# Optimization experiments

Hardware: AMD Instinct MI355X
Metric: run time of the kernel (lower is better)

Reference implementation:

```python
import math
import jax
import jax.numpy as jnp
from jax import lax

D_MODEL = 1024
BATCH = 8
SEQ = 2048
DEPTH = 2

GRID_W = 64
CTX_LEN = 256
N_MIXERS = 2
N_MLA = (DEPTH + 1) // 2
N_HYENA = DEPTH // 2

MLA_HEADS = 16
QK_NOPE = 64
QK_ROPE = 32
QK_DIM = QK_NOPE + QK_ROPE
V_HEAD = 64
Q_LORA = 512
KV_LORA = 256
ROPE_THETA = 10000.0
Q_BLOCK = 128

HY_BANDS = 16
HY_POS_DIM = 1 + 2 * HY_BANDS
HY_FILTER_HIDDEN = 64
HY_DECAY_SLOW = math.log(100.0) / 1.5
HY_DECAY_FAST = math.log(100.0) / 0.3
HY_FILTER_INIT = 0.02

D_FF = 2816

EPS = 1e-6
F32 = jnp.float32


def rmsnorm(x, g):
    xf = x.astype(F32)
    y = xf * lax.rsqrt(jnp.mean(xf * xf, axis=-1, keepdims=True) + EPS)
    return (y * g.astype(F32)).astype(x.dtype)


def modulate(h, shift, scale):
    return h * (1 + scale) + shift


def dwconv3(x, w, b):
    xp = jnp.pad(x, ((0, 0), (1, 1), (0, 0)))
    return xp[:, :-2] * w[0] + xp[:, 1:-1] * w[1] + xp[:, 2:] * w[2] + b


def axial_rope_tables(rows):
    row = jnp.repeat(jnp.arange(rows, dtype=F32), GRID_W)
    col = jnp.tile(jnp.arange(GRID_W, dtype=F32), rows)
    half = QK_ROPE // 2
    inv_freq = ROPE_THETA ** (-jnp.arange(0, half, 2, dtype=F32) / half)
    ang_r = row[:, None] * inv_freq
    ang_c = col[:, None] * inv_freq
    ang = jnp.concatenate([ang_r, ang_r, ang_c, ang_c], axis=-1)
    return jnp.cos(ang), jnp.sin(ang)


def apply_axial_rope(x, cos, sin):
    q = QK_ROPE // 4
    xf = x.astype(F32)
    rot = jnp.concatenate([-xf[..., q:2 * q], xf[..., :q], -xf[..., 3 * q:], xf[..., 2 * q:3 * q]], axis=-1)
    return (xf * cos + rot * sin).astype(x.dtype)


def mla_queries(h, w_dq, g_q, w_uq, cos, sin):
    B, L, _ = h.shape
    cq = rmsnorm(h @ w_dq, g_q)
    q = (cq @ w_uq).reshape(B, L, MLA_HEADS, QK_DIM)
    q_nope, q_pe = q[..., :QK_NOPE], q[..., QK_NOPE:]
    if cos is not None:
        q_pe = apply_axial_rope(q_pe, cos[None, :, None, :], sin[None, :, None, :])
    return jnp.concatenate([q_nope, q_pe], axis=-1)


def mla_keys_values(h, w_dkv, g_kv, w_uk, w_uv, cos, sin):
    B, L, _ = h.shape
    kv = h @ w_dkv
    ckv = rmsnorm(kv[..., :KV_LORA], g_kv)
    k_pe = kv[..., KV_LORA:]
    if cos is not None:
        k_pe = apply_axial_rope(k_pe, cos[None], sin[None])
    k_nope = (ckv @ w_uk).reshape(B, L, MLA_HEADS, QK_NOPE)
    v = (ckv @ w_uv).reshape(B, L, MLA_HEADS, V_HEAD)
    k_pe = jnp.broadcast_to(k_pe[:, :, None, :], (B, L, MLA_HEADS, QK_ROPE))
    return jnp.concatenate([k_nope, k_pe], axis=-1), v


def block_attention(q, k, v):
    B, Lq, H, dk = q.shape
    nblk = Lq // Q_BLOCK
    scale = 1.0 / math.sqrt(dk)
    qb = q.reshape(B, nblk, Q_BLOCK, H, dk).transpose(1, 0, 2, 3, 4)

    def one_block(qblk):
        s = jnp.einsum('bqhd,bkhd->bhqk', qblk, k).astype(F32) * scale
        p = jax.nn.softmax(s, axis=-1).astype(v.dtype)
        return jnp.einsum('bhqk,bkhd->bqhd', p, v)

    o = lax.map(one_block, qb)
    return o.transpose(1, 0, 2, 3, 4).reshape(B, Lq, H * v.shape[-1])


def hyena_pos_features(L):
    t = jnp.linspace(0.0, 1.0, L, dtype=F32)
    w = 2.0 * math.pi * jnp.arange(L, dtype=F32) / L
    f = jnp.linspace(1e-4, HY_BANDS - 1, HY_BANDS, dtype=F32)
    z = jnp.concatenate([t[:, None], jnp.cos(w[:, None] * f), -jnp.sin(w[:, None] * f)], axis=-1)
    return t, z


def hyena_filters(L, f_w1, f_b1, f_freq1, f_w2, f_b2, f_freq2, f_w3, decay):
    t, z = hyena_pos_features(L)
    h = jnp.sin(f_freq1.astype(F32) * (z @ f_w1.astype(F32) + f_b1.astype(F32)))
    h = jnp.sin(f_freq2.astype(F32) * (h @ f_w2.astype(F32) + f_b2.astype(F32)))
    h = h @ f_w3.astype(F32)
    window = jnp.exp(-t[:, None] * jnp.abs(decay.astype(F32))[None, :])
    d = h.shape[1] // 2
    return h[:, :d] * window, h[:, d:] * window


def two_sided_fftconv(u, h_fwd, h_bwd):
    L = u.shape[1]
    filt = jnp.concatenate([h_fwd, jnp.zeros((1, h_fwd.shape[1]), F32), h_bwd[1:][::-1]], axis=0)
    filt_f = jnp.fft.rfft(filt, n=2 * L, axis=0)
    u_f = jnp.fft.rfft(u.astype(F32), n=2 * L, axis=1)
    y = jnp.fft.irfft(u_f * filt_f[None], n=2 * L, axis=1)[:, :L]
    return y.astype(u.dtype)


def hyena_mixer(u, w_in, b_in, conv_w, conv_b, f_w1, f_b1, f_freq1, f_w2, f_b2, f_freq2, f_w3, decay, d_bias, w_out, b_out):
    L = u.shape[1]
    z = dwconv3(u @ w_in + b_in, conv_w, conv_b)
    x1, x2, v = jnp.split(z, 3, axis=-1)
    h_fwd, h_bwd = hyena_filters(L, f_w1, f_b1, f_freq1, f_w2, f_b2, f_freq2, f_w3, decay)
    v = v * x2
    y = (two_sided_fftconv(v, h_fwd, h_bwd) + v * d_bias) * x1
    return y @ w_out + b_out


def conv_ffn(h, w_up, conv_w, conv_b, w_down):
    z = dwconv3(h @ w_up, conv_w, conv_b)
    a, g = jnp.split(z, 2, axis=-1)
    return (jax.nn.silu(g) * a) @ w_down


def setup_inputs(seed: int = 0) -> dict:
    key = jax.random.key(seed)
    ks = jax.random.split(key, 40)
    D = D_MODEL

    def nrm(i, shape, scale):
        return jax.random.normal(ks[i], shape, F32) * scale

    def gain(i, shape):
        return 1.0 + nrm(i, shape, 0.05)

    decay_base = jnp.linspace(HY_DECAY_SLOW, HY_DECAY_FAST, D, dtype=F32)
    return {
        'x': nrm(0, (BATCH, SEQ, D), 1.0),
        'c': nrm(1, (BATCH, D), 1.0),
        'ctx': nrm(2, (BATCH, CTX_LEN, D), 1.0),
        'c_ctx': nrm(3, (D,), 1.0),
        'mod_w': nrm(4, (DEPTH, D, 6 * D), D ** -0.5),
        'mod_b': nrm(5, (DEPTH, 6 * D), 0.02),
        'norm_mix_g': gain(6, (DEPTH, D)),
        'norm_ffn_g': gain(7, (DEPTH, D)),
        'mla_w_dq': nrm(8, (N_MLA, D, Q_LORA), D ** -0.5),
        'mla_g_q': gain(9, (N_MLA, Q_LORA)),
        'mla_w_uq': nrm(10, (N_MLA, Q_LORA, MLA_HEADS * QK_DIM), Q_LORA ** -0.5),
        'mla_w_dkv': nrm(11, (N_MLA, D, KV_LORA + QK_ROPE), D ** -0.5),
        'mla_g_kv': gain(12, (N_MLA, KV_LORA)),
        'mla_w_uk': nrm(13, (N_MLA, KV_LORA, MLA_HEADS * QK_NOPE), KV_LORA ** -0.5),
        'mla_w_uv': nrm(14, (N_MLA, KV_LORA, MLA_HEADS * V_HEAD), KV_LORA ** -0.5),
        'mla_w_o': nrm(15, (N_MLA, MLA_HEADS * V_HEAD, D), (MLA_HEADS * V_HEAD) ** -0.5),
        'hy_w_in': nrm(16, (N_HYENA, D, 3 * D), D ** -0.5),
        'hy_b_in': nrm(17, (N_HYENA, 3 * D), 0.02),
        'hy_conv_w': nrm(18, (N_HYENA, 3, 3 * D), 3 ** -0.5),
        'hy_conv_b': nrm(19, (N_HYENA, 3 * D), 0.02),
        'hy_f_w1': nrm(20, (N_HYENA, HY_POS_DIM, HY_FILTER_HIDDEN), HY_POS_DIM ** -0.5),
        'hy_f_b1': nrm(21, (N_HYENA, HY_FILTER_HIDDEN), 0.1),
        'hy_f_freq1': gain(22, (N_HYENA, HY_FILTER_HIDDEN)),
        'hy_f_w2': nrm(23, (N_HYENA, HY_FILTER_HIDDEN, HY_FILTER_HIDDEN), HY_FILTER_HIDDEN ** -0.5),
        'hy_f_b2': nrm(24, (N_HYENA, HY_FILTER_HIDDEN), 0.1),
        'hy_f_freq2': gain(25, (N_HYENA, HY_FILTER_HIDDEN)),
        'hy_f_w3': nrm(26, (N_HYENA, HY_FILTER_HIDDEN, 2 * D), HY_FILTER_INIT),
        'hy_decay': decay_base[None, :] * (1.0 + nrm(27, (N_HYENA, D), 0.05)),
        'hy_d_bias': nrm(28, (N_HYENA, D), 1.0),
        'hy_w_out': nrm(29, (N_HYENA, D, D), D ** -0.5),
        'hy_b_out': nrm(30, (N_HYENA, D), 0.02),
        'ffn_w_up': nrm(31, (DEPTH, D, 2 * D_FF), D ** -0.5),
        'ffn_conv_w': nrm(32, (DEPTH, 3, 2 * D_FF), 3 ** -0.5),
        'ffn_conv_b': nrm(33, (DEPTH, 2 * D_FF), 0.02),
        'ffn_w_down': nrm(34, (DEPTH, D_FF, D), D_FF ** -0.5),
        'final_g': gain(35, (D,)),
    }


def reference(x, c, ctx, c_ctx, mod_w, mod_b, norm_mix_g, norm_ffn_g,
              mla_w_dq, mla_g_q, mla_w_uq, mla_w_dkv, mla_g_kv, mla_w_uk, mla_w_uv, mla_w_o,
              hy_w_in, hy_b_in, hy_conv_w, hy_conv_b, hy_f_w1, hy_f_b1, hy_f_freq1, hy_f_w2, hy_f_b2,
              hy_f_freq2, hy_f_w3, hy_decay, hy_d_bias, hy_w_out, hy_b_out,
              ffn_w_up, ffn_conv_w, ffn_conv_b, ffn_w_down, final_g):
    L = x.shape[1]
    ROWS = L // GRID_W
    cos, sin = axial_rope_tables(ROWS)
    silu_c = jax.nn.silu(c)
    silu_cc = jax.nn.silu(c_ctx)
    h_ctx = ctx
    for i in range(DEPTH):
        last = i == DEPTH - 1
        j = i // N_MIXERS
        mod_x = silu_c @ mod_w[i] + mod_b[i]
        mod_c = silu_cc @ mod_w[i] + mod_b[i]
        sh1, sc1, g1, sh2, sc2, g2 = [m[:, None, :] for m in jnp.split(mod_x, 6, axis=-1)]
        csh1, csc1, cg1, csh2, csc2, cg2 = jnp.split(mod_c, 6, axis=-1)
        hx = modulate(rmsnorm(x, norm_mix_g[i]), sh1, sc1)
        if i % N_MIXERS == 0:
            hc = modulate(rmsnorm(h_ctx, norm_mix_g[i]), csh1, csc1)
            qx = mla_queries(hx, mla_w_dq[j], mla_g_q[j], mla_w_uq[j], cos, sin)
            kx, vx = mla_keys_values(hx, mla_w_dkv[j], mla_g_kv[j], mla_w_uk[j], mla_w_uv[j], cos, sin)
            kc, vc = mla_keys_values(hc, mla_w_dkv[j], mla_g_kv[j], mla_w_uk[j], mla_w_uv[j], None, None)
            ox = block_attention(qx, jnp.concatenate([kc, kx], axis=1), jnp.concatenate([vc, vx], axis=1))
            x = x + g1 * (ox @ mla_w_o[j])
            if not last:
                qc = mla_queries(hc, mla_w_dq[j], mla_g_q[j], mla_w_uq[j], None, None)
                oc = block_attention(qc, kc, vc)
                h_ctx = h_ctx + cg1 * (oc @ mla_w_o[j])
        else:
            hy = (hy_w_in[j], hy_b_in[j], hy_conv_w[j], hy_conv_b[j], hy_f_w1[j], hy_f_b1[j], hy_f_freq1[j],
                  hy_f_w2[j], hy_f_b2[j], hy_f_freq2[j], hy_f_w3[j], hy_decay[j], hy_d_bias[j],
                  hy_w_out[j], hy_b_out[j])
            x = x + g1 * hyena_mixer(hx, *hy)
            if not last:
                hc = modulate(rmsnorm(h_ctx, norm_mix_g[i]), csh1, csc1)
                h_ctx = h_ctx + cg1 * hyena_mixer(hc, *hy)
        ffn = (ffn_w_up[i], ffn_conv_w[i], ffn_conv_b[i], ffn_w_down[i])
        x = x + g2 * conv_ffn(modulate(rmsnorm(x, norm_ffn_g[i]), sh2, sc2), *ffn)
        if not last:
            h_ctx = h_ctx + cg2 * conv_ffn(modulate(rmsnorm(h_ctx, norm_ffn_g[i]), csh2, csc2), *ffn)
    return rmsnorm(x, final_g)
```

## Files before the change

kernel.hip:

```cpp
#include <hip/hip_runtime.h>
#include <hip/hip_cooperative_groups.h>
#include <cstdio>
namespace cg = cooperative_groups;

typedef unsigned short bf16_t;
typedef short bf16x8 __attribute__((ext_vector_type(8)));
typedef float f32x4 __attribute__((ext_vector_type(4)));
typedef float f32x16 __attribute__((ext_vector_type(16)));

#define LDS_BYTES 163840
#define HALF_LDS 81920
#define NPHASE 19

struct P {
  const float *x, *c, *ctx, *c_ctx, *mod_w, *mod_b, *norm_mix_g, *norm_ffn_g;
  const float *w_dq, *g_q, *w_uq, *w_dkv, *g_kv, *w_uk, *w_uv, *w_o;
  const float *hy_w_in, *hy_b_in, *hy_conv_w, *hy_conv_b, *f_w1, *f_b1, *f_freq1, *f_w2, *f_b2, *f_freq2, *f_w3, *hy_decay, *hy_d_bias, *hy_w_out, *hy_b_out;
  const float *ffn_w_up, *ffn_conv_w, *ffn_conv_b, *ffn_w_down, *final_g;
  float* X;
  bf16_t *wt_dq, *wt_dkv, *wt_uq, *wt_uk, *wt_uv, *wt_o, *wt_hin, *wt_hout, *wt_up0, *wt_up1, *wt_dn0, *wt_dn1;
  float *modv, *rq, *rkv, *modp;
  unsigned* bar;
  bf16_t *wt_f3, *h2bf;
  bf16_t *Rf, *kpe, *hxc, *cq, *kv, *Q, *Kn, *Vt, *act, *x1h, *vvT, *Yp;
// ... 165 lines not shown
      acc[0] += s0[0] * w[u]; acc[1] += s0[1] * w[u]; acc[2] += s0[2] * w[u]; acc[3] += s0[3] * w[u];
      acc[4] += s1[0] * w[u]; acc[5] += s1[1] * w[u]; acc[6] += s1[2] * w[u]; acc[7] += s1[3] * w[u];
      acc[8] += s2 * w[u];
    }
  }
#pragma unroll
  for (int r = 0; r < 9; ++r) red[(kg * 9 + r) * 64 + (tid & 63)] = acc[r];
  __syncthreads();
  for (int o = tid; o < 9 * 64; o += 256) {
    const int r = o >> 6, cl = o & 63;
    const float sm = red[(0 * 9 + r) * 64 + cl] + red[(1 * 9 + r) * 64 + cl] + red[(2 * 9 + r) * 64 + cl] + red[(3 * 9 + r) * 64 + cl];
    p.modp[(size_t)ks * 110592 + (size_t)(layer * 9 + r) * 6144 + cb * 64 + cl] = sm;
  }
  __syncthreads();
}

__device__ __forceinline__ void prep_filter(CP& p, char* smem, int it) {
  const int tid = get_tid();
  float* z = (float*)smem;
  float* h1 = z + 8 * 33;
  float* h2 = h1 + 8 * 64;
  const int t0 = it * 8;
  for (int idx = tid; idx < 8 * 33; idx += 256) {
    const int pp = idx / 33, i = idx - pp * 33;
    const int t = t0 + pp;
    float v;
    if (i == 0) v = (float)t * (1.0f / 2047.0f);
    else {
      const int k = (i - 1) & 15;
      const float w = (6.283185307179586f * (float)t) / 2048.0f;
      const float f = 1e-4f + (float)k * ((15.0f - 1e-4f) / 15.0f);
      const float a = w * f;
      v = (i <= 16) ? __cosf(a) : -__sinf(a);
    }
    z[idx] = v;
  }
  __syncthreads();
  for (int idx = tid; idx < 8 * 64; idx += 256) {
    const int pp = idx >> 6, j = idx & 63;
    float s = p.f_b1[j];
#pragma unroll
    for (int i = 0; i < 33; ++i) s += z[pp * 33 + i] * p.f_w1[i * 64 + j];
    h1[idx] = __sinf(p.f_freq1[j] * s);
  }
  __syncthreads();
  for (int idx = tid; idx < 8 * 64; idx += 256) {
    const int pp = idx >> 6, j = idx & 63;
    float s = p.f_b2[j];
#pragma unroll 16
    for (int i = 0; i < 64; ++i) s += h1[pp * 64 + i] * p.f_w2[i * 64 + j];
    h2[idx] = __sinf(p.f_freq2[j] * s);
  }
  __syncthreads();
  for (int idx = tid; idx < 8 * 64; idx += 256) p.h2bf[(size_t)t0 * 64 + idx] = f2bf(h2[idx]);
  __syncthreads();
}

__device__ __forceinline__ void phase_prep(CP& p, char* smem) {
  const int total = 768 + 256 + 6064;
  for (int it = get_bid(); it < total; it += VGRID) {
    if (it < 768) prep_modvec(p, smem, it);
    else if (it < 1024) prep_filter(p, smem, it - 768);
    else prep_weight_tile(p, smem, it - 1024);
  }
}

template <bool PART>
__device__ __forceinline__ void normmod_row2(const float* __restrict__ src, const float* __restrict__ g, const float* __restrict__ sh, const float* __restrict__ sc, bf16_t* __restrict__ dst, int lane, const float* __restrict__ bsh = nullptr) {
  f32x4 v[2][4]; float ss0 = 0.f, ss1 = 0.f;
#pragma unroll
  for (int i = 0; i < 4; ++i) { v[0][i] = *(const f32x4*)(src + lane * 4 + 256 * i); v[1][i] = *(const f32x4*)(src + 1024 + lane * 4 + 256 * i); }
#pragma unroll
  for (int i = 0; i < 4; ++i) {
    ss0 += v[0][i][0] * v[0][i][0] + v[0][i][1] * v[0][i][1] + v[0][i][2] * v[0][i][2] + v[0][i][3] * v[0][i][3];
    ss1 += v[1][i][0] * v[1][i][0] + v[1][i][1] * v[1][i][1] + v[1][i][2] * v[1][i][2] + v[1][i][3] * v[1][i][3];
  }
  ss0 = wave_sum(ss0); ss1 = wave_sum(ss1);
  const float r0 = rsqrtf(ss0 * (1.0f / 1024.0f) + 1e-6f), r1 = rsqrtf(ss1 * (1.0f / 1024.0f) + 1e-6f);
#pragma unroll
  for (int i = 0; i < 4; ++i) {
    const int k = lane * 4 + 256 * i;
    const f32x4 g4 = *(const f32x4*)(g + k);
    f32x4 s4 = *(const f32x4*)(sh + k), c4 = *(const f32x4*)(sc + k);
    if (PART) {
#pragma unroll
      for (int q = 1; q < 4; ++q) { s4 += *(const f32x4*)(sh + (size_t)q * 110592 + k); c4 += *(const f32x4*)(sc + (size_t)q * 110592 + k); }
      s4 += *(const f32x4*)(bsh + k); c4 += *(const f32x4*)(bsh + 1024 + k);
    }
    float y[4], z[4];
#pragma unroll
    for (int j = 0; j < 4; ++j) { const float gm = g4[j] * (1.f + c4[j]); y[j] = (v[0][i][j] * r0) * gm + s4[j]; z[j] = (v[1][i][j] * r1) * gm + s4[j]; }
    uint2 u; u.x = pack2(y[0], y[1]); u.y = pack2(y[2], y[3]);
    *(uint2*)(dst + k) = u;
    u.x = pack2(z[0], z[1]); u.y = pack2(z[2], z[3]);
    *(uint2*)(dst + 1024 + k) = u;
  }
}

__device__ __forceinline__ void phase_normmod_kv(CP& p) {
  const int lane = get_tid() & 63, wv = get_tid() >> 6;
  const float* g = p.norm_mix_g;
  for (int idx = get_bid() * 256 + get_tid(); idx < 110592; idx += VGRID * 256) {
    const int lr = idx / 6144; const int n = idx - lr * 6144; const int layer = lr / 9;
    p.modv[idx] = p.modp[idx] + p.modp[110592 + idx] + p.modp[2 * 110592 + idx] + p.modp[3 * 110592 + idx] + p.mod_b[layer * 6144 + n];
  }
  for (int r = (get_bid() * 4 + wv) * 2; r < 18432; r += VGRID * 8) {
    const int b = r / 2304, pp = r - b * 2304;
    const float* src; const float* mv;
    if (pp < 256) { src = p.ctx + ((size_t)b * 256 + pp) * 1024; mv = p.modp + (size_t)8 * 6144; }
    else { src = p.x + ((size_t)b * 2048 + pp - 256) * 1024; mv = p.modp + (size_t)b * 6144; }
    normmod_row2<true>(src, g, mv, mv + 1024, p.hxc + (size_t)r * 1024, lane, p.mod_b);
  }
}
__device__ __forceinline__ void phase_normmod_x(CP& p, const float* g, int layer, int chunk) {
  const int lane = get_tid() & 63, wv = get_tid() >> 6;
  for (int r = (get_bid() * 4 + wv) * 2; r < 16384; r += VGRID * 8) {
    const int b = r >> 11;
    const float* mv = p.modv + (size_t)(layer * 9 + b) * 6144 + chunk * 1024;
    normmod_row2<false>(p.X + (size_t)r * 1024, g, mv, mv + 1024, p.hxc + (size_t)r * 1024, lane);
  }
}
__device__ __forceinline__ void phase_final_norm(CP& p) {
  const int lane = get_tid() & 63, wv = get_tid() >> 6;
  for (int r = get_bid() * 4 + wv; r < 16384; r += VGRID * 4) {
    float* row = p.X + (size_t)r * 1024;
    f32x4 v[4]; float ss = 0.f;
#pragma unroll
    for (int i = 0; i < 4; ++i) { v[i] = *(const f32x4*)(row + lane * 4 + 256 * i); ss += v[i][0] * v[i][0] + v[i][1] * v[i][1] + v[i][2] * v[i][2] + v[i][3] * v[i][3]; }
    ss = wave_sum(ss);
    const float rr = rsqrtf(ss * (1.0f / 1024.0f) + 1e-6f);
#pragma unroll
    for (int i = 0; i < 4; ++i) {
      const int k = lane * 4 + 256 * i;
      const f32x4 g4 = *(const f32x4*)(p.final_g + k);
      f32x4 o; o[0] = v[i][0] * rr * g4[0]; o[1] = v[i][1] * rr * g4[1]; o[2] = v[i][2] * rr * g4[2]; o[3] = v[i][3] * rr * g4[3];
      *(f32x4*)(row + k) = o;
    }
  }
}

__device__ __forceinline__ void phase_rowstat(CP& p) {
  const int lane = get_tid() & 63, wv = get_tid() >> 6;
  for (int r = get_bid() * 4 + wv; r < 18432; r += VGRID * 4) {
    const int b = r / 2304, pp = r - b * 2304;
    const bf16_t* kvr = p.kv + (size_t)r * 288;
    {
      const uint2 u = *(const uint2*)(kvr + lane * 4);
      const float a0 = bf2f((bf16_t)(u.x & 0xffff)), a1 = bf2f((bf16_t)(u.x >> 16)), a2 = bf2f((bf16_t)(u.y & 0xffff)), a3 = bf2f((bf16_t)(u.y >> 16));
      float ss = a0 * a0 + a1 * a1 + a2 * a2 + a3 * a3;
      ss = wave_sum(ss);
      if (lane == 0) p.rkv[r] = rsqrtf(ss * (1.0f / 256.0f) + 1e-6f);
    }
    {
      const int i = lane & 31;
      const float xv = bf2f(kvr[256 + i]);
      const float ov = __shfl_xor(xv, 8);
      float res = xv;
      if (pp >= 256) {
        const int t = pp - 256;
        const int quarter = i >> 3, idx = i & 7;
        const float pos = (quarter < 2) ? (float)(t >> 6) : (float)(t & 63);
        const float inv = exp2f(-(float)idx * (13.287712379549449f / 8.0f));
        const float ang = pos * inv;
        const float cs = __cosf(ang), sn = __sinf(ang);
        res = xv * cs + ((quarter & 1) ? ov : -ov) * sn;
      }
      if (lane < 32) p.kpe[(size_t)r * 32 + i] = f2bf(res);
    }
    if (pp >= 256) {
      const int xr = b * 2048 + pp - 256;
      const uint4 u = *(const uint4*)(p.cq + (size_t)xr * 512 + lane * 8);
      const unsigned uu[4] = {u.x, u.y, u.z, u.w};
      float ss = 0.f;
#pragma unroll
      for (int j = 0; j < 4; ++j) { const float a = bf2f((bf16_t)(uu[j] & 0xffff)), bb = bf2f((bf16_t)(uu[j] >> 16)); ss += a * a + bb * bb; }
      ss = wave_sum(ss);
      if (lane == 0) p.rq[xr] = rsqrtf(ss * (1.0f / 512.0f) + 1e-6f);
    }
  }
}

struct EpiStore {
  static constexpr int KIND = 0;
  bf16_t* out; int ld; int ostride; const float* rs;
  __device__ __forceinline__ void c4(int g, int rig, int col, f32x4 v) const {
    const size_t row = (size_t)g * ostride + rig;
    const float s = rs ? rs[row] : 1.f;
    uint2 u; u.x = pack2(v[0] * s, v[1] * s); u.y = pack2(v[2] * s, v[3] * s);
    *(uint2*)(out + row * ld + col) = u;
  }
};
struct EpiVt {
  static constexpr int KIND = 1;
  bf16_t* out; const float* rs;
  __device__ __forceinline__ void r4(int g, int rig, int col, f32x4 v) const {
    const size_t row = (size_t)g * 2304 + rig;
    const f32x4 s = *(const f32x4*)(rs + row);
    uint2 u; u.x = pack2(v[0] * s[0], v[1] * s[1]); u.y = pack2(v[2] * s[2], v[3] * s[3]);
    *(uint2*)(out + ((size_t)g * 1024 + col) * 2304 + rig) = u;
  }
};
struct EpiFilt {
  static constexpr int KIND = 1;
  bf16_t* Rf; const float* decay;
  __device__ __forceinline__ void r4(int g, int rig, int col, f32x4 v) const {
    const int c = col & 1023; const bool bwd = col >= 1024;
    const float dec = fabsf(decay[c]);
    bf16_t* rp = Rf + (size_t)c * 4096;
#pragma unroll
    for (int j = 0; j < 4; ++j) {
      const int t = rig + j;
      const float val = v[j] * __expf(-(float)t * (1.0f / 2047.0f) * dec);
      if (!bwd) rp[2048 - t] = f2bf(val);
      else if (t > 0) rp[2048 + t] = f2bf(val);
      else rp[0] = 0;
    }
  }
};
struct EpiResid {
  static constexpr int KIND = 0;
  float* X; const float* base; const float* gate; const float* bias;
  __device__ __forceinline__ void c4(int g, int rig, int col, f32x4 v) const {
    const size_t o = ((size_t)g * 2048 + rig) * 1024 + col;
    const f32x4 bs = *(const f32x4*)(base + o);
    const f32x4 gt = *(const f32x4*)(gate + (size_t)g * 6144 + col);
    f32x4 bi = {0.f, 0.f, 0.f, 0.f};
    if (bias) bi = *(const f32x4*)(bias + col);
    f32x4 r;
#pragma unroll
    for (int j = 0; j < 4; ++j) r[j] = bs[j] + gt[j] * (v[j] + bi[j]);
    *(f32x4*)(X + o) = r;
  }
};
template <int MODE>
struct EpiConv {
  static constexpr int KIND = 2;
  const float* cw; const float* cb; int NC; const float* pre_bias;
  bf16_t* o0; bf16_t* o1;
  __device__ __forceinline__ int norig(int nt, int cl) const {
    if (MODE == 0) return (cl >> 6) * 2816 + nt * 64 + (cl & 63);
    if (nt < 8) return nt * 128 + cl;
    return 1024 + (cl >> 6) * 1024 + (nt - 8) * 64 + (cl & 63);
  }
  __device__ __forceinline__ void finish(const float* Z, int g, int rig0, int nt) const {
    const int tid = get_tid();
    if (MODE == 0 || nt < 8) {
      const int f = tid & 63, q = tid >> 6;
      const int p0 = 1 + 32 * q, p1 = (p0 + 32 < 127) ? p0 + 32 : 127;
      if (MODE == 0) {
        const int na = norig(nt, f), ng = norig(nt, 64 + f);
        const float a0 = cw[na], a1 = cw[NC + na], a2 = cw[2 * NC + na], ab = cb[na];
        const float g0 = cw[ng], g1 = cw[NC + ng], g2 = cw[2 * NC + ng], gb = cb[ng];
        float am = Z[(p0 - 1) * 132 + f], ac = Z[p0 * 132 + f], gm = Z[(p0 - 1) * 132 + 64 + f], gc = Z[p0 * 132 + 64 + f];
#pragma unroll 2
        for (int pl = p0; pl < p1; ++pl) {
          const float an = Z[(pl + 1) * 132 + f], gn = Z[(pl + 1) * 132 + 64 + f];
          const int pos = rig0 + pl;
          if (pos < 2048) {
            const float av = a0 * am + a1 * ac + a2 * an + ab;
            const float gv = g0 * gm + g1 * gc + g2 * gn + gb;
            o0[((size_t)g * 2048 + pos) * 2816 + nt * 64 + f] = f2bf(av * gv / (1.f + __expf(-gv)));
          }
          am = ac; ac = an; gm = gc; gc = gn;
        }
      } else {
#pragma unroll
        for (int fh = 0; fh < 2; ++fh) {
          const int cl = fh * 64 + f;
          const int na = norig(nt, cl);
          const float a0 = cw[na], a1 = cw[NC + na], a2 = cw[2 * NC + na], ab = cb[na];
          float am = Z[(p0 - 1) * 132 + cl], ac = Z[p0 * 132 + cl];
#pragma unroll 2
          for (int pl = p0; pl < p1; ++pl) {
            const float an = Z[(pl + 1) * 132 + cl];
            const int pos = rig0 + pl;
            if (pos < 2048) o0[((size_t)g * 2048 + pos) * 1024 + nt * 128 + cl] = f2bf(a0 * am + a1 * ac + a2 * an + ab);
            am = ac; ac = an;
          }
        }
      }
    } else {
      const int pl = tid & 127, fh = tid >> 7;
      const int pos = rig0 + pl;
      if (pl >= 1 && pl <= 126 && pos < 2048) {
        const int fb = nt - 8;
#pragma unroll 2
        for (int f = fh * 32; f < fh * 32 + 32; ++f) {
          const int na = norig(nt, f), nb = norig(nt, 64 + f);
          const float va = cw[na] * Z[(pl - 1) * 132 + f] + cw[NC + na] * Z[pl * 132 + f] + cw[2 * NC + na] * Z[(pl + 1) * 132 + f] + cb[na];
          const float vb = cw[nb] * Z[(pl - 1) * 132 + 64 + f] + cw[NC + nb] * Z[pl * 132 + 64 + f] + cw[2 * NC + nb] * Z[(pl + 1) * 132 + 64 + f] + cb[nb];
          o1[(size_t)(fb * 64 + f) * 16384 + g * 2048 + pos] = f2bf(va * vb);
        }
      }
    }
  }
};

#define GLDS16(gp, lp) __builtin_amdgcn_global_load_lds((const unsigned*)(gp), (__attribute__((address_space(3))) unsigned*)(lp), 16, 0, 0)

template <bool SWAP, class Epi>
__device__ __forceinline__ void gemm_job(char* smem, const bf16_t* __restrict__ A, int lda, const bf16_t* __restrict__ Bt, int K, int N,
                                         int tpg, int a_gstride, int a_goff, int step, int halo, int grows, int MTS, int voff, int vid0, int grid, const Epi& epi) {
  const int tid = get_tid512(), lane = tid & 63, wid = tid >> 6, wr = wid >> 1, wc = wid & 1, fr = lane & 15, fq = lane >> 4;
  const int NT = (N + 255) >> 8, MT = MTS >> 1, ntiles = MT * NT, nk = K >> 5;
  const int full = MT >> 3;
  int v = vid0;
  if (v < voff) v += ((voff - v + grid - 1) / grid) * grid;
  const int rdoff = ((fq ^ ((0x78 >> (((fr >> 2) & 3) * 2)) & 3)) << 4);
  for (; v < voff + ntiles; v += grid) {
    const int w = v - voff;
    int mt, nt;
    if (w < full * 8 * NT) { const int sr = w / (8 * NT), rem = w - sr * 8 * NT; nt = rem >> 3; mt = sr * 8 + (rem & 7); }
    else { const int w2 = w - full * 8 * NT, rl = MT - full * 8; nt = w2 / rl; mt = full * 8 + (w2 - nt * rl); }
    unsigned ap[2], bp[2];
#pragma unroll
    for (int i = 0; i < 2; ++i) {
      const int b = tid * 16 + i * 8192;
      const int r = b >> 6;
      const int cs = (b & 63) >> 4;
      const int c = ((cs ^ ((0x78 >> (((r >> 2) & 3) * 2)) & 3)) << 3);
      const int sub = 2 * mt + (r >> 7);
      const int g = sub / tpg, ti = sub - g * tpg;
      int rig = ti * step - halo + (r & 127); rig = rig < 0 ? 0 : (rig > grows - 1 ? grows - 1 : rig);
      ap[i] = (unsigned)((g * a_gstride + a_goff + rig) * lda + c);
      int br = nt * 256 + r; br = br > N - 1 ? N - 1 : br;
      bp[i] = (unsigned)(br * K + c);
    }
    f32x4 acc[4][8];
#pragma unroll
    for (int m = 0; m < 4; ++m)
#pragma unroll
      for (int n = 0; n < 8; ++n) acc[m][n] = (f32x4){0.f, 0.f, 0.f, 0.f};
#pragma unroll
    for (int st = 0; st < 3; ++st) {
      if (st < nk) {
        char* nb = smem + st * 32768;
#pragma unroll
        for (int i = 0; i < 2; ++i) GLDS16(A + (size_t)(ap[i] + st * 32), nb + tid * 16 + i * 8192);
#pragma unroll
        for (int i = 0; i < 2; ++i) GLDS16(Bt + (size_t)(bp[i] + st * 32), nb + 16384 + tid * 16 + i * 8192);
      }
    }
    for (int t = 0; t < nk; ++t) {
      if (t + 2 < nk) asm volatile("s_waitcnt vmcnt(8)" ::: "memory");
      else if (t + 1 < nk) asm volatile("s_waitcnt vmcnt(4)" ::: "memory");
      else asm volatile("s_waitcnt vmcnt(0)" ::: "memory");
      __builtin_amdgcn_s_barrier();
      asm volatile("" ::: "memory");
      if (t + 3 < nk) {
        char* nb = smem + ((t + 3) & 3) * 32768;
        const int ko = (t + 3) * 32;
#pragma unroll
        for (int i = 0; i < 2; ++i) GLDS16(A + (size_t)(ap[i] + ko), nb + tid * 16 + i * 8192);
#pragma unroll
        for (int i = 0; i < 2; ++i) GLDS16(Bt + (size_t)(bp[i] + ko), nb + 16384 + tid * 16 + i * 8192);
      }
      const char* sa = smem + (t & 3) * 32768; const char* sb = sa + 16384;
      bf16x8 af[4];
#pragma unroll
      for (int m = 0; m < 4; ++m) af[m] = *(const bf16x8*)(sa + (wr * 64 + m * 16 + fr) * 64 + rdoff);
#pragma unroll
      for (int nh = 0; nh < 4; ++nh) {
        bf16x8 bf[2];
#pragma unroll
        for (int n = 0; n < 2; ++n) bf[n] = *(const bf16x8*)(sb + (wc * 128 + (nh * 2 + n) * 16 + fr) * 64 + rdoff);
#pragma unroll
        for (int m = 0; m < 4; ++m)
#pragma unroll
          for (int n = 0; n < 2; ++n)
            acc[m][nh * 2 + n] = SWAP ? __builtin_amdgcn_mfma_f32_16x16x32_bf16(bf[n], af[m], acc[m][nh * 2 + n], 0, 0, 0)
                                      : __builtin_amdgcn_mfma_f32_16x16x32_bf16(af[m], bf[n], acc[m][nh * 2 + n], 0, 0, 0);
      }
    }
    __syncthreads();
    const int te = get_tid512();
    const int fr_e = te & 15, fq_e = (te & 63) >> 4, wr_e = te >> 7, wc_e = (te >> 6) & 1;
    const int sub = 2 * mt + (wr_e >> 1);
    const int g = sub / tpg, ti = sub - g * tpg;
    const int rig0 = ti * step - halo;
    const int rw = (wr_e & 1) * 64;
    if constexpr (Epi::KIND == 0) {
#pragma unroll
      for (int m = 0; m < 4; ++m) {
        const int rig = rig0 + rw + m * 16 + fr_e;
#pragma unroll
        for (int n = 0; n < 8; ++n) {
          const int col = nt * 256 + wc_e * 128 + n * 16 + fq_e * 4;
          if (col < N) epi.c4(g, rig, col, acc[m][n]);
        }
      }
    } else if constexpr (Epi::KIND == 1) {
#pragma unroll
      for (int m = 0; m < 4; ++m) {
        const int rig = rig0 + rw + m * 16 + fq_e * 4;
#pragma unroll
        for (int n = 0; n < 8; ++n) {
          const int col = nt * 256 + wc_e * 128 + n * 16 + fr_e;
          if (col < N) epi.r4(g, rig, col, acc[m][n]);
        }
      }
    } else {
      float* Z = (float*)smem + (wr_e >> 1) * (128 * 132);
#pragma unroll
      for (int h = 0; h < 2; ++h) {
        const int nt2 = nt * 2 + h;
        if (wc_e == h) {
#pragma unroll
          for (int n = 0; n < 8; ++n) {
            const int cl = n * 16 + fq_e * 4;
            f32x4 b4 = {0.f, 0.f, 0.f, 0.f};
            if (epi.pre_bias) b4 = *(const f32x4*)(epi.pre_bias + epi.norig(nt2, cl));
#pragma unroll
            for (int m = 0; m < 4; ++m) {
              const int rl = rw + m * 16 + fr_e;
              const int pos = rig0 + rl;
              const bool ok = pos >= 0 && pos < grows;
              f32x4 vv = acc[m][n] + b4;
              if (!ok) vv = (f32x4){0.f, 0.f, 0.f, 0.f};
              *(f32x4*)(Z + rl * 132 + cl) = vv;
            }
          }
        }
        __syncthreads();
        epi.finish(Z, g, rig0, nt2);
        __syncthreads();
      }
    }
    asm volatile("s_waitcnt vmcnt(0)" ::: "memory");
    __syncthreads();
  }
}

__device__ __forceinline__ void phase_attn(CP& p, char* smem, int vid0, int grid) {
  bf16_t* Ks = (bf16_t*)smem;
  bf16_t* Vs = (bf16_t*)(smem + 64 * 104 * 2);
  const int tid = get_tid(), lane = tid & 63, w = tid >> 6, r = lane & 31, hh = lane >> 5;
  const float cs = 1.4426950408889634f * 0.10206207261596577f;
  for (int it = vid0; it < 2048; it += grid) {
    const int qt = it & 15, h = (it >> 4) & 15, b = it >> 8;
    const int t = qt * 128 + w * 32 + r;
    const size_t xrow = (size_t)b * 2048 + t;
    const bf16_t* qp = p.Q + xrow * 1536 + h * 96;
    bf16x8 qf[6];
#pragma unroll
    for (int kk = 0; kk < 4; ++kk) qf[kk] = *(const bf16x8*)(qp + 16 * kk + 8 * hh);
#pragma unroll
    for (int part = 0; part < 2; ++part) {
      const bf16_t* pp = qp + 64 + 16 * part;
      const bf16x8 mine = *(const bf16x8*)(pp + 8 * hh), oth = *(const bf16x8*)(pp + 8 * (1 - hh));
      const float posf = part == 0 ? (float)(t >> 6) : (float)(t & 63);
      union { unsigned u[4]; bf16x8 v; } o;
      float res[8];
#pragma unroll
      for (int j = 0; j < 8; ++j) {
        const float inv = exp2f(-(float)j * (13.287712379549449f / 8.0f));
        const float ang = posf * inv;
        const float c = __cosf(ang), s = __sinf(ang);
        const float m = bf2f((bf16_t)mine[j]), ov = bf2f((bf16_t)oth[j]);
        res[j] = m * c + (hh ? ov : -ov) * s;
      }
#pragma unroll
      for (int j = 0; j < 4; ++j) o.u[j] = pack2(res[2 * j], res[2 * j + 1]);
      qf[4 + part] = o.v;
    }
    f32x16 oacc[2];
#pragma unroll
    for (int i = 0; i < 16; ++i) { oacc[0][i] = 0.f; oacc[1][i] = 0.f; }
    float mrun = -INFINITY, lrun = 0.f;
    const size_t kvrow0 = (size_t)b * 2304;
    const bf16_t* kn_base = p.Kn + kvrow0 * 1024 + h * 64;
    const bf16_t* kpe_base = p.kpe + kvrow0 * 32;
    const bf16_t* vt_base = p.Vt + ((size_t)(b * 16 + h) * 64) * 2304;
    uint4 rk0, rk1, rp, rv0, rv1;
    const int srow = tid >> 3, sch = tid & 7;
#define ATT_GLOAD(kt) do { \
      rk0 = *(const uint4*)(kn_base + (size_t)((kt) * 64 + srow) * 1024 + sch * 8); \
      rk1 = *(const uint4*)(kn_base + (size_t)((kt) * 64 + srow + 32) * 1024 + sch * 8); \
      rv0 = *(const uint4*)(vt_base + (size_t)srow * 2304 + (kt) * 64 + sch * 8); \
      rv1 = *(const uint4*)(vt_base + (size_t)(srow + 32) * 2304 + (kt) * 64 + sch * 8); \
      rp = *(const uint4*)(kpe_base + (size_t)((kt) * 64 + (tid >> 2)) * 32 + (tid & 3) * 8); } while (0)
    ATT_GLOAD(0);
    for (int kt = 0; kt < 36; ++kt) {
      __syncthreads();
      {
        *(uint4*)(Ks + srow * 104 + sch * 8) = rk0;
        *(uint4*)(Ks + (srow + 32) * 104 + sch * 8) = rk1;
        uint2 lo, hi;
        lo.x = rv0.x; lo.y = rv0.y; hi.x = rv0.z; hi.y = rv0.w;
        *(uint2*)(Vs + srow * 68 + sch * 8) = lo; *(uint2*)(Vs + srow * 68 + sch * 8 + 4) = hi;
        lo.x = rv1.x; lo.y = rv1.y; hi.x = rv1.z; hi.y = rv1.w;
        *(uint2*)(Vs + (srow + 32) * 68 + sch * 8) = lo; *(uint2*)(Vs + (srow + 32) * 68 + sch * 8 + 4) = hi;
      }
      *(uint4*)(Ks + (tid >> 2) * 104 + 64 + (tid & 3) * 8) = rp;
      __syncthreads();
      if (kt + 1 < 36) ATT_GLOAD(kt + 1);
      f32x16 s[2];
#pragma unroll
      for (int t2 = 0; t2 < 2; ++t2) {
#pragma unroll
        for (int i = 0; i < 16; ++i) s[t2][i] = 0.f;
#pragma unroll
        for (int kk = 0; kk < 6; ++kk) {
          const bf16x8 a = *(const bf16x8*)(Ks + (32 * t2 + r) * 104 + 16 * kk + 8 * hh);
          s[t2] = __builtin_amdgcn_mfma_f32_32x32x16_bf16(a, qf[kk], s[t2], 0, 0, 0);
        }
      }
      float mx = s[0][0];
#pragma unroll
      for (int i = 1; i < 16; ++i) mx = fmaxf(mx, s[0][i]);
#pragma unroll
      for (int i = 0; i < 16; ++i) mx = fmaxf(mx, s[1][i]);
      mx = fmaxf(mx, __shfl_xor(mx, 32));
      const float mnew = fmaxf(mrun, mx * cs);
      const float alpha = __builtin_amdgcn_exp2f(mrun - mnew);
      mrun = mnew;
      float psum = 0.f;
      bf16x8 pf[4];
#pragma unroll
      for (int t2 = 0; t2 < 2; ++t2)
#pragma unroll
        for (int hf = 0; hf < 2; ++hf) {
          union { unsigned u[4]; bf16x8 v; } cvp;
#pragma unroll
          for (int i = 0; i < 4; ++i) {
            const float p0 = __builtin_amdgcn_exp2f(s[t2][hf * 8 + 2 * i] * cs - mnew);
            const float p1 = __builtin_amdgcn_exp2f(s[t2][hf * 8 + 2 * i + 1] * cs - mnew);
            psum += p0 + p1;
            cvp.u[i] = pack2(p0, p1);
          }
          pf[t2 * 2 + hf] = cvp.v;
        }
      lrun = lrun * alpha + psum;
#pragma unroll
      for (int i = 0; i < 16; ++i) { oacc[0][i] *= alpha; oacc[1][i] *= alpha; }
#pragma unroll
      for (int dt = 0; dt < 2; ++dt)
#pragma unroll
        for (int s4 = 0; s4 < 4; ++s4) {
          const bf16_t* vp = Vs + (32 * dt + r) * 68 + 16 * s4 + 4 * hh;
          const uint2 lo = *(const uint2*)vp, hi = *(const uint2*)(vp + 8);
          union { uint4 u; bf16x8 v; } cv; cv.u.x = lo.x; cv.u.y = lo.y; cv.u.z = hi.x; cv.u.w = hi.y;
          oacc[dt] = __builtin_amdgcn_mfma_f32_32x32x16_bf16(cv.v, pf[s4], oacc[dt], 0, 0, 0);
        }
    }
    const float ltot = lrun + __shfl_xor(lrun, 32);
    const float inv = 1.f / ltot;
    bf16_t* op = p.hxc + xrow * 1024 + h * 64;
#pragma unroll
    for (int dt = 0; dt < 2; ++dt)
#pragma unroll
      for (int i4 = 0; i4 < 4; ++i4) {
        const int d = 32 * dt + 8 * i4 + 4 * hh;
        uint2 u; u.x = pack2(oacc[dt][4 * i4] * inv, oacc[dt][4 * i4 + 1] * inv); u.y = pack2(oacc[dt][4 * i4 + 2] * inv, oacc[dt][4 * i4 + 3] * inv);
        *(uint2*)(op + d) = u;
      }
  }
}

__device__ __forceinline__ void phase_hyconv(CP& p, char* smem) {
  bf16_t* cp = (bf16_t*)smem;
  bf16_t* Vl = (bf16_t*)(smem + 4 * 8256);
  const int tid = get_tid(), lane = tid & 63, w = tid >> 6, i16 = lane & 15, g4 = lane >> 4;
  const int si = (-i16) & 3;
  const int ocb = 64 * w;
  for (int c = get_bid(); c < 1024; c += VGRID) {
    __syncthreads();
#pragma unroll
    for (int i = 0; i < 2; ++i) { const int ch = tid + 256 * i; *(uint4*)(cp + ch * 8) = *(const uint4*)(p.Rf + (size_t)c * 4096 + ch * 8); }
#pragma unroll
    for (int i = 0; i < 8; ++i) {
      const int q = tid + 256 * i; const int b = q >> 8, l8 = q & 255; const int m1 = l8 >> 3, m2 = (l8 & 7) * 8;
      *(uint4*)(Vl + (8 + m1 * 8 + b) * 80 + m2) = *(const uint4*)(p.vvT + (size_t)c * 16384 + b * 2048 + l8 * 8);
    }
    if (tid < 144) {
      const int colp = tid / 9, part = tid - colp * 9;
      const int col = colp < 8 ? colp : 256 + colp;
      uint4 zz; zz.x = 0; zz.y = 0; zz.z = 0; zz.w = 0;
      *(uint4*)(Vl + col * 80 + part * 8) = zz;
    }
    __syncthreads();
#pragma unroll
    for (int s = 1; s < 4; ++s)
#pragma unroll
      for (int i = 0; i < 2; ++i) {
        const int ch = tid + 256 * i;
        unsigned e[8];
#pragma unroll
        for (int j = 0; j < 8; ++j) { const int idx = 8 * ch + s + j; e[j] = idx < 4096 ? (unsigned)cp[idx] : 0u; }
        uint4 u; u.x = e[0] | (e[1] << 16); u.y = e[2] | (e[3] << 16); u.z = e[4] | (e[5] << 16); u.w = e[6] | (e[7] << 16);
        *(uint4*)(cp + s * 4128 + 8 * ch) = u;
      }
    __syncthreads();
    const bf16_t* abase = cp + si * 4128 + (2048 - i16 - si + 8 * g4);
    f32x4 acc[4][4];
#pragma unroll
    for (int m = 0; m < 4; ++m)
#pragma unroll
      for (int n = 0; n < 4; ++n) acc[m][n] = (f32x4){0.f, 0.f, 0.f, 0.f};
    for (int dl = -31; dl <= 31; ++dl) {
      bf16x8 af[4][2];
#pragma unroll
      for (int mt = 0; mt < 4; ++mt)
#pragma unroll
        for (int kk = 0; kk < 2; ++kk) {
          const bf16_t* ap = abase - 64 * dl - 16 * mt + 32 * kk;
          const uint2 lo = *(const uint2*)ap, hi = *(const uint2*)(ap + 4);
          union { uint4 u; bf16x8 v; } cv; cv.u.x = lo.x; cv.u.y = lo.y; cv.u.z = hi.x; cv.u.w = hi.y;
          af[mt][kk] = cv.v;
        }
#pragma unroll
      for (int jt = 0; jt < 4; ++jt) {
        const int in0 = ocb + 16 * jt - 8 * dl;
        if (in0 >= -8 && in0 <= 248) {
          const bf16_t* bp = Vl + (in0 + 8 + i16) * 80 + 8 * g4;
          const bf16x8 b0 = *(const bf16x8*)bp, b1 = *(const bf16x8*)(bp + 32);
#pragma unroll
          for (int mt = 0; mt < 4; ++mt) {
            acc[mt][jt] = __builtin_amdgcn_mfma_f32_16x16x32_bf16(af[mt][0], b0, acc[mt][jt], 0, 0, 0);
            acc[mt][jt] = __builtin_amdgcn_mfma_f32_16x16x32_bf16(af[mt][1], b1, acc[mt][jt], 0, 0, 0);
          }
        }
      }
    }
    const float db = p.hy_d_bias[c];
#pragma unroll
    for (int mt = 0; mt < 4; ++mt)
#pragma unroll
      for (int jt = 0; jt < 4; ++jt) {
        const int col = ocb + 16 * jt + i16;
        const int n1 = col >> 3, b = col & 7;
        const int n2 = 16 * mt + 4 * g4;
        const uint2 vv = *(const uint2*)(Vl + (col + 8) * 80 + n2);
        const float y0 = acc[mt][jt][0] + bf2f((bf16_t)(vv.x & 0xffff)) * db;
        const float y1 = acc[mt][jt][1] + bf2f((bf16_t)(vv.x >> 16)) * db;
        const float y2 = acc[mt][jt][2] + bf2f((bf16_t)(vv.y & 0xffff)) * db;
        const float y3 = acc[mt][jt][3] + bf2f((bf16_t)(vv.y >> 16)) * db;
        uint2 u; u.x = pack2(y0, y1); u.y = pack2(y2, y3);
        *(uint2*)(p.Yp + (size_t)c * 16384 + b * 2048 + n1 * 64 + n2) = u;
      }
  }
}

__device__ __forceinline__ void phase_transmul(CP& p, char* smem) {
  bf16_t* tl = (bf16_t*)smem;
  const int tid = get_tid();
  for (int it = get_bid(); it < 4096; it += VGRID) {
    const int ct = it & 15, rt = it >> 4;
    const int c0 = ct * 64, r0 = rt * 64;
    __syncthreads();
#pragma unroll
    for (int i = 0; i < 2; ++i) {
      const int ci = tid + 256 * i; const int cc = ci >> 3, ch = ci & 7;
      const uint4 u = *(const uint4*)(p.Yp + (size_t)(c0 + cc) * 16384 + r0 + ch * 8);
      unsigned* d = (unsigned*)(tl + cc * 66 + ch * 8);
      d[0] = u.x; d[1] = u.y; d[2] = u.z; d[3] = u.w;
    }
    __syncthreads();
    const int row = tid >> 2, cq = tid & 3;
    const bf16_t* xp = p.x1h + (size_t)(r0 + row) * 1024 + c0 + cq * 16;
    const uint4 xa = *(const uint4*)xp, xb = *(const uint4*)(xp + 8);
    const unsigned xs[8] = {xa.x, xa.y, xa.z, xa.w, xb.x, xb.y, xb.z, xb.w};
    unsigned o[8];
#pragma unroll
    for (int j = 0; j < 8; ++j) {
      const float y0 = bf2f(tl[(cq * 16 + 2 * j) * 66 + row]) * bf2f((bf16_t)(xs[j] & 0xffff));
      const float y1 = bf2f(tl[(cq * 16 + 2 * j + 1) * 66 + row]) * bf2f((bf16_t)(xs[j] >> 16));
      o[j] = pack2(y0, y1);
    }
    bf16_t* op = p.hxc + (size_t)(r0 + row) * 1024 + c0 + cq * 16;
    uint4 oa; oa.x = o[0]; oa.y = o[1]; oa.z = o[2]; oa.w = o[3];
    uint4 ob; ob.x = o[4]; ob.y = o[5]; ob.z = o[6]; ob.w = o[7];
    *(uint4*)op = oa; *(uint4*)(op + 8) = ob;
  }
}
// ... 335 lines not shown
```

Baseline: 1.899 ms.

## Restructure GEMM main loop to double-buffered BK=64 with register-prefetched LDS fragments

The bf16 MFMA GEMM job moves from a 4-stage ring of K=32 tiles with fine-grained vmcnt waits to two 64 KB buffers holding K=64 tiles, with a new XOR swizzle over 128-byte rows. Inside each stage, B fragments are software-pipelined through registers one group ahead and A fragments for the second K half are loaded midway, with sched_barrier fences to hold the order. This halves the barriers per K and overlaps LDS reads with MFMA. In exchange, each stage waits on vmcnt(0), so global-load latency is hidden only one stage deep, and K must now be a multiple of 64.

```diff
diff --git a/kernel.hip b/kernel.hip
--- a/kernel.hip
+++ b/kernel.hip
@@ -491,23 +491,22 @@
 __device__ __forceinline__ void gemm_job(char* smem, const bf16_t* __restrict__ A, int lda, const bf16_t* __restrict__ Bt, int K, int N,
                                          int tpg, int a_gstride, int a_goff, int step, int halo, int grows, int MTS, int voff, int vid0, int grid, const Epi& epi) {
   const int tid = get_tid512(), lane = tid & 63, wid = tid >> 6, wr = wid >> 1, wc = wid & 1, fr = lane & 15, fq = lane >> 4;
-  const int NT = (N + 255) >> 8, MT = MTS >> 1, ntiles = MT * NT, nk = K >> 5;
+  const int NT = (N + 255) >> 8, MT = MTS >> 1, ntiles = MT * NT, ns = K >> 6;
   const int full = MT >> 3;
   int v = vid0;
   if (v < voff) v += ((voff - v + grid - 1) / grid) * grid;
-  const int rdoff = ((fq ^ ((0x78 >> (((fr >> 2) & 3) * 2)) & 3)) << 4);
+  const int swz = (fr >> 1) & 7;
   for (; v < voff + ntiles; v += grid) {
     const int w = v - voff;
     int mt, nt;
     if (w < full * 8 * NT) { const int sr = w / (8 * NT), rem = w - sr * 8 * NT; nt = rem >> 3; mt = sr * 8 + (rem & 7); }
     else { const int w2 = w - full * 8 * NT, rl = MT - full * 8; nt = w2 / rl; mt = full * 8 + (w2 - nt * rl); }
-    unsigned ap[2], bp[2];
-#pragma unroll
-    for (int i = 0; i < 2; ++i) {
-      const int b = tid * 16 + i * 8192;
-      const int r = b >> 6;
-      const int cs = (b & 63) >> 4;
-      const int c = ((cs ^ ((0x78 >> (((r >> 2) & 3) * 2)) & 3)) << 3);
+    unsigned ap[4], bp[4];
+#pragma unroll
+    for (int i = 0; i < 4; ++i) {
+      const int r = (tid >> 3) + 64 * i;
+      const int cs = tid & 7;
+      const int c = ((cs ^ ((r >> 1) & 7)) << 3);
       const int sub = 2 * mt + (r >> 7);
       const int g = sub / tpg, ti = sub - g * tpg;
       int rig = ti * step - halo + (r & 127); rig = rig < 0 ? 0 : (rig > grows - 1 ? grows - 1 : rig);
@@ -521,44 +520,45 @@
 #pragma unroll
       for (int n = 0; n < 8; ++n) acc[m][n] = (f32x4){0.f, 0.f, 0.f, 0.f};
 #pragma unroll
-    for (int st = 0; st < 3; ++st) {
-      if (st < nk) {
-        char* nb = smem + st * 32768;
-#pragma unroll
-        for (int i = 0; i < 2; ++i) GLDS16(A + (size_t)(ap[i] + st * 32), nb + tid * 16 + i * 8192);
-#pragma unroll
-        for (int i = 0; i < 2; ++i) GLDS16(Bt + (size_t)(bp[i] + st * 32), nb + 16384 + tid * 16 + i * 8192);
-      }
-    }
-    for (int t = 0; t < nk; ++t) {
-      if (t + 2 < nk) asm volatile("s_waitcnt vmcnt(8)" ::: "memory");
-      else if (t + 1 < nk) asm volatile("s_waitcnt vmcnt(4)" ::: "memory");
-      else asm volatile("s_waitcnt vmcnt(0)" ::: "memory");
+    for (int i = 0; i < 4; ++i) { GLDS16(A + (size_t)ap[i], smem + tid * 16 + i * 8192); GLDS16(Bt + (size_t)bp[i], smem + 32768 + tid * 16 + i * 8192); }
+    for (int st = 0; st < ns; ++st) {
+      asm volatile("s_waitcnt vmcnt(0)" ::: "memory");
       __builtin_amdgcn_s_barrier();
       asm volatile("" ::: "memory");
-      if (t + 3 < nk) {
-        char* nb = smem + ((t + 3) & 3) * 32768;
-        const int ko = (t + 3) * 32;
-#pragma unroll
-        for (int i = 0; i < 2; ++i) GLDS16(A + (size_t)(ap[i] + ko), nb + tid * 16 + i * 8192);
-#pragma unroll
-        for (int i = 0; i < 2; ++i) GLDS16(Bt + (size_t)(bp[i] + ko), nb + 16384 + tid * 16 + i * 8192);
-      }
-      const char* sa = smem + (t & 3) * 32768; const char* sb = sa + 16384;
-      bf16x8 af[4];
-#pragma unroll
-      for (int m = 0; m < 4; ++m) af[m] = *(const bf16x8*)(sa + (wr * 64 + m * 16 + fr) * 64 + rdoff);
-#pragma unroll
-      for (int nh = 0; nh < 4; ++nh) {
-        bf16x8 bf[2];
-#pragma unroll
-        for (int n = 0; n < 2; ++n) bf[n] = *(const bf16x8*)(sb + (wc * 128 + (nh * 2 + n) * 16 + fr) * 64 + rdoff);
+      if (st + 1 < ns) {
+        char* nb = smem + ((st + 1) & 1) * 65536;
+        const int ko = (st + 1) * 64;
+#pragma unroll
+        for (int i = 0; i < 4; ++i) { GLDS16(A + (size_t)(ap[i] + ko), nb + tid * 16 + i * 8192); GLDS16(Bt + (size_t)(bp[i] + ko), nb + 32768 + tid * 16 + i * 8192); }
+      }
+      const char* sa = smem + (st & 1) * 65536 + (wr * 64 + fr) * 128;
+      const char* sb = smem + (st & 1) * 65536 + 32768 + (wc * 128 + fr) * 128;
+      bf16x8 afA[4], afB[4], bfb[2][2];
+#pragma unroll
+      for (int m = 0; m < 4; ++m) afA[m] = *(const bf16x8*)(sa + m * 2048 + ((fq ^ swz) << 4));
+#pragma unroll
+      for (int n = 0; n < 2; ++n) bfb[0][n] = *(const bf16x8*)(sb + n * 2048 + ((fq ^ swz) << 4));
+#pragma unroll
+      for (int gq = 0; gq < 8; ++gq) {
+        const int ks = gq >> 2, nh = gq & 3;
+        if (gq < 7) {
+          const int ks2 = (gq + 1) >> 2, nh2 = (gq + 1) & 3;
+#pragma unroll
+          for (int n = 0; n < 2; ++n) bfb[(gq + 1) & 1][n] = *(const bf16x8*)(sb + (nh2 * 2 + n) * 2048 + (((ks2 * 4 + fq) ^ swz) << 4));
+        }
+        if (gq == 3) {
+#pragma unroll
+          for (int m = 0; m < 4; ++m) afB[m] = *(const bf16x8*)(sa + m * 2048 + (((4 + fq) ^ swz) << 4));
+        }
+        __builtin_amdgcn_sched_barrier(0);
 #pragma unroll
         for (int m = 0; m < 4; ++m)
 #pragma unroll
-          for (int n = 0; n < 2; ++n)
-            acc[m][nh * 2 + n] = SWAP ? __builtin_amdgcn_mfma_f32_16x16x32_bf16(bf[n], af[m], acc[m][nh * 2 + n], 0, 0, 0)
-                                      : __builtin_amdgcn_mfma_f32_16x16x32_bf16(af[m], bf[n], acc[m][nh * 2 + n], 0, 0, 0);
+          for (int n = 0; n < 2; ++n) {
+            const bf16x8 av = ks ? afB[m] : afA[m];
+            acc[m][nh * 2 + n] = SWAP ? __builtin_amdgcn_mfma_f32_16x16x32_bf16(bfb[gq & 1][n], av, acc[m][nh * 2 + n], 0, 0, 0)
+                                      : __builtin_amdgcn_mfma_f32_16x16x32_bf16(av, bfb[gq & 1][n], acc[m][nh * 2 + n], 0, 0, 0);
+          }
       }
     }
     __syncthreads();
```

After: 1.813 ms. 1.05x faster.
